# Kernel optimization log

Measured on AMD Instinct MI355X. Metric: run time of the kernel, lower is better.

Reference implementation:

```python
"""Hybrid bidirectional encoder trunk, DEPTH layers, parallel head groups (Hymba-style).

Each layer:
  h = RMSNorm(x)
  [q | k | v | gu | gv] = h @ w_in              (one combined input projection)
  group A (windowed GQA): per-head QK RMSNorm, rotary (theta 1e4, full head dim),
      each token attends to keys with |i-j| <= 128, softmax with a learned per-head
      sink logit in the denominator; evaluated in banded 128-query blocks.
  group B (chunked spatial gating): gu, gv -> GELU; LayerNorm(gv); within chunks of
      128 positions f = W_s[h] @ gv + b_s[h] (full 128x128, bidirectional); out = gu * f
  mix = concat(RMSNorm(attn_out), RMSNorm(sgu_out)) @ w_o ; x = x + mix
  x = x + W_down( silu(g) * u ),  [g | u] = DWConv3_centred( RMSNorm(x) @ w_up )
Inputs: x (BATCH, SEQ, D_MODEL) float32 plus per-layer parameters stacked over DEPTH.
Output: (BATCH, SEQ, D_MODEL).
"""
import jax, jax.numpy as jnp
from jax import lax

D_MODEL = 2048
BATCH = 8
SEQ = 2048
DEPTH = 2

HEAD_DIM = 128
ATTN_WIDTH = D_MODEL // 2
N_Q_HEADS = ATTN_WIDTH // HEAD_DIM
N_KV_HEADS = max(1, N_Q_HEADS // 4)
GQA_GROUP = N_Q_HEADS // N_KV_HEADS
KV_WIDTH = N_KV_HEADS * HEAD_DIM
WINDOW = 128
BLOCK = 128
GMLP_WIDTH = D_MODEL - ATTN_WIDTH
GMLP_HEAD_DIM = 128
N_GMLP_HEADS = GMLP_WIDTH // GMLP_HEAD_DIM
CHUNK = 128
IN_WIDTH = ATTN_WIDTH + 2 * KV_WIDTH + 2 * GMLP_WIDTH
D_FF = 5632
CONV_WIDTH = 3
ROPE_THETA = 10000.0
EPS = 1e-6
MASK_VALUE = -1e30


def rms_norm(x, g):
    xf = x.astype(jnp.float32)
    y = xf * lax.rsqrt(jnp.mean(xf * xf, axis=-1, keepdims=True) + EPS)
    return (y * g.astype(jnp.float32)).astype(x.dtype)


def layer_norm(x, g, b):
    xf = x.astype(jnp.float32)
    mu = jnp.mean(xf, axis=-1, keepdims=True)
    xc = xf - mu
    y = xc * lax.rsqrt(jnp.mean(xc * xc, axis=-1, keepdims=True) + EPS)
    return (y * g.astype(jnp.float32) + b.astype(jnp.float32)).astype(x.dtype)


def rope_tables(seq):
    inv_freq = ROPE_THETA ** (-jnp.arange(0, HEAD_DIM, 2, dtype=jnp.float32) / HEAD_DIM)
    ang = jnp.arange(seq, dtype=jnp.float32)[:, None] * inv_freq[None, :]
    return jnp.cos(ang), jnp.sin(ang)


def apply_rope(x, cos, sin):
    xf = x.astype(jnp.float32)
    x1, x2 = jnp.split(xf, 2, axis=-1)
    c = cos[None, :, None, :]
    s = sin[None, :, None, :]
    return jnp.concatenate([x1 * c - x2 * s, x2 * c + x1 * s], axis=-1).astype(x.dtype)


def banded_window_attention(q, k, v, sink):
    B, S, _, D = q.shape
    nb = S // BLOCK
    qb = q.reshape(B, nb, BLOCK, N_KV_HEADS, GQA_GROUP, D)

    def band(t):
        tp = jnp.pad(t, ((0, 0), (BLOCK, BLOCK), (0, 0), (0, 0)))
        tp = tp.reshape(B, nb + 2, BLOCK, N_KV_HEADS, D)
        return jnp.concatenate([tp[:, :-2], tp[:, 1:-1], tp[:, 2:]], axis=2)

    kb, vb = band(k), band(v)
    s = jnp.einsum('bnqhgd,bnkhd->bnhgqk', qb, kb).astype(jnp.float32) * (D ** -0.5)
    blk = jnp.arange(nb)[:, None, None]
    q_pos = blk * BLOCK + jnp.arange(BLOCK)[None, :, None]
    k_pos = blk * BLOCK - BLOCK + jnp.arange(3 * BLOCK)[None, None, :]
    valid = (jnp.abs(k_pos - q_pos) <= WINDOW) & (k_pos >= 0) & (k_pos < S)
    s = jnp.where(valid[None, :, None, None], s, MASK_VALUE)
    sk = sink.astype(jnp.float32).reshape(N_KV_HEADS, GQA_GROUP)[None, None, :, :, None, None]
    m = jnp.maximum(jnp.max(s, axis=-1, keepdims=True), sk)
    p = jnp.exp(s - m)
    probs = p / (jnp.sum(p, axis=-1, keepdims=True) + jnp.exp(sk - m))
    out = jnp.einsum('bnhgqk,bnkhd->bnqhgd', probs.astype(v.dtype), vb)
    return out.reshape(B, S, N_Q_HEADS * D)


def chunked_spatial_gating(u, v, ln_g, ln_b, w_s, b_s):
    B, S, _ = u.shape
    nc = S // CHUNK
    vn = layer_norm(v, ln_g, ln_b).reshape(B, nc, CHUNK, N_GMLP_HEADS, GMLP_HEAD_DIM)
    f = jnp.einsum('hpq,bcqhd->bcphd', w_s, vn) + b_s.T[None, None, :, :, None]
    return u * f.reshape(B, S, GMLP_WIDTH)


def depthwise_conv_centred(h, w, b):
    S = h.shape[1]
    half = CONV_WIDTH // 2
    hp = jnp.pad(h, ((0, 0), (half, half), (0, 0)))
    out = b
    for t in range(CONV_WIDTH):
        out = out + hp[:, t:t + S] * w[t]
    return out


def conv_gated_ffn(h, w_up, conv_w, conv_b, w_down):
    a = depthwise_conv_centred(h @ w_up, conv_w, conv_b)
    g, u = jnp.split(a, 2, axis=-1)
    return (jax.nn.silu(g) * u) @ w_down


def setup_inputs(seed: int = 0) -> dict:
    key = jax.random.key(seed)
    ks = jax.random.split(key, 20)
    f32 = jnp.float32
    nrm = lambda k, shape, scale: jax.random.normal(k, shape, f32) * scale
    res_scale = (2.0 * DEPTH) ** -0.5
    return {
        "x": jax.random.normal(ks[0], (BATCH, SEQ, D_MODEL), f32),
        "norm1_g": 1.0 + nrm(ks[1], (DEPTH, D_MODEL), 0.02),
        "w_in": nrm(ks[2], (DEPTH, D_MODEL, IN_WIDTH), D_MODEL ** -0.5),
        "q_norm_g": 1.0 + nrm(ks[3], (DEPTH, HEAD_DIM), 0.02),
        "k_norm_g": 1.0 + nrm(ks[4], (DEPTH, HEAD_DIM), 0.02),
        "sink": nrm(ks[5], (DEPTH, N_Q_HEADS), 0.5),
        "sgu_ln_g": 1.0 + nrm(ks[6], (DEPTH, GMLP_WIDTH), 0.02),
        "sgu_ln_b": nrm(ks[7], (DEPTH, GMLP_WIDTH), 0.02),
        "w_s": nrm(ks[8], (DEPTH, N_GMLP_HEADS, CHUNK, CHUNK), 0.5 * CHUNK ** -0.5),
        "b_s": 1.0 + nrm(ks[9], (DEPTH, N_GMLP_HEADS, CHUNK), 0.02),
        "attn_out_g": 1.0 + nrm(ks[10], (DEPTH, ATTN_WIDTH), 0.02),
        "sgu_out_g": 1.0 + nrm(ks[11], (DEPTH, GMLP_WIDTH), 0.02),
        "w_o": nrm(ks[12], (DEPTH, D_MODEL, D_MODEL), D_MODEL ** -0.5 * res_scale),
        "norm2_g": 1.0 + nrm(ks[13], (DEPTH, D_MODEL), 0.02),
        "w_up": nrm(ks[14], (DEPTH, D_MODEL, 2 * D_FF), D_MODEL ** -0.5),
        "conv_w": nrm(ks[15], (DEPTH, CONV_WIDTH, 2 * D_FF), CONV_WIDTH ** -0.5),
        "conv_b": nrm(ks[16], (DEPTH, 2 * D_FF), 0.01),
        "w_down": nrm(ks[17], (DEPTH, D_FF, D_MODEL), D_FF ** -0.5 * res_scale),
    }


def reference(x, norm1_g, w_in, q_norm_g, k_norm_g, sink, sgu_ln_g, sgu_ln_b, w_s, b_s,
              attn_out_g, sgu_out_g, w_o, norm2_g, w_up, conv_w, conv_b, w_down):
    B, S, _ = x.shape
    cos, sin = rope_tables(S)
    splits = [ATTN_WIDTH, ATTN_WIDTH + KV_WIDTH, ATTN_WIDTH + 2 * KV_WIDTH,
              ATTN_WIDTH + 2 * KV_WIDTH + GMLP_WIDTH]
    for l in range(DEPTH):
        h = rms_norm(x, norm1_g[l])
        q, k, v, gu, gv = jnp.split(h @ w_in[l], splits, axis=-1)
        q = apply_rope(rms_norm(q.reshape(B, S, N_Q_HEADS, HEAD_DIM), q_norm_g[l]), cos, sin)
        k = apply_rope(rms_norm(k.reshape(B, S, N_KV_HEADS, HEAD_DIM), k_norm_g[l]), cos, sin)
        v = v.reshape(B, S, N_KV_HEADS, HEAD_DIM)
        attn = banded_window_attention(q, k, v, sink[l])
        sgu = chunked_spatial_gating(jax.nn.gelu(gu), jax.nn.gelu(gv),
                                     sgu_ln_g[l], sgu_ln_b[l], w_s[l], b_s[l])
        mixed = jnp.concatenate([rms_norm(attn, attn_out_g[l]), rms_norm(sgu, sgu_out_g[l])], axis=-1)
        x = x + mixed @ w_o[l]
        x = x + conv_gated_ffn(rms_norm(x, norm2_g[l]), w_up[l], conv_w[l], conv_b[l], w_down[l])
    return x
```

## Files before the change

kernel.hip:

```cpp
#include <hip/hip_runtime.h>
#include <hip/hip_cooperative_groups.h>
#include <cstdio>
#include <cstdint>
namespace cg = cooperative_groups;

#define LAS __attribute__((address_space(3)))
typedef unsigned short bf16_t;
typedef short bf16x8 __attribute__((ext_vector_type(8)));
typedef short s16x4 __attribute__((ext_vector_type(4)));
typedef float f32x4 __attribute__((ext_vector_type(4)));
typedef float f32x2 __attribute__((ext_vector_type(2)));
typedef float f32x16 __attribute__((ext_vector_type(16)));
typedef unsigned u32x4 __attribute__((ext_vector_type(4)));
typedef unsigned u32x2 __attribute__((ext_vector_type(2)));
typedef __bf16 bf16x2_t __attribute__((ext_vector_type(2)));

constexpr int T = 16384, SEQ = 2048, DM = 2048, NIN = 3584, DFF = 5632, NUP = 11264, DEPTH = 2;
constexpr float EPS = 1e-6f;
constexpr float LOG2E = 1.4426950408889634f;

constexpr size_t SZ_WIN = (size_t)NIN * DM * 2, SZ_WO = (size_t)DM * DM * 2, SZ_WUP = (size_t)NUP * DM * 2, SZ_WDN = (size_t)DM * DFF * 2;
constexpr size_t OFF_WIN = 0;
constexpr size_t OFF_WO = OFF_WIN + DEPTH * SZ_WIN;
constexpr size_t OFF_WUP = OFF_WO + DEPTH * SZ_WO;
constexpr size_t OFF_WDN = OFF_WUP + DEPTH * SZ_WUP;
constexpr size_t OFF_WS = OFF_WDN + DEPTH * SZ_WDN;
constexpr size_t OFF_COS = OFF_WS + (size_t)DEPTH * 8 * 128 * 128 * 2;
constexpr size_t OFF_SIN = OFF_COS + (size_t)SEQ * 64 * 4;
constexpr size_t OFF_XB = OFF_SIN + (size_t)SEQ * 64 * 4;
constexpr size_t OFF_XSS = OFF_XB + (size_t)T * DM * 2;
constexpr size_t OFF_Q = OFF_XSS + (size_t)T * 32 * 4;
constexpr size_t OFF_K = OFF_Q + (size_t)T * 1024 * 2;
constexpr size_t OFF_V = OFF_K + (size_t)T * 256 * 2;
constexpr size_t OFF_GU = OFF_V + (size_t)T * 256 * 2;
constexpr size_t OFF_GV = OFF_GU + (size_t)T * 1024 * 2;
constexpr size_t OFF_MIX = OFF_GV + (size_t)T * 1024 * 2;
constexpr size_t OFF_QSS = OFF_MIX + (size_t)T * DM * 2;
constexpr size_t OFF_KSS = OFF_QSS + (size_t)T * 32 * 4;
constexpr size_t OFF_GVS = OFF_KSS + (size_t)T * 8 * 4;
constexpr size_t OFF_ACT = OFF_GVS + (size_t)T * 32 * 4;
constexpr size_t OFF_HALO = OFF_ACT + (size_t)T * DFF * 2;
constexpr size_t WS_END = OFF_HALO + (size_t)(T / 64 * 4) * NUP * 2;

constexpr int LDS_BYTES = 147456;

__device__ __forceinline__ unsigned cvt_pk_bf16(float lo, float hi) { f32x2 v = {lo, hi}; bf16x2_t b = __builtin_convertvector(v, bf16x2_t); return __builtin_bit_cast(unsigned, b); }
__device__ __forceinline__ float bf_lo(unsigned u) { return __uint_as_float(u << 16); }
__device__ __forceinline__ float bf_hi(unsigned u) { return __uint_as_float(u & 0xffff0000u); }
__device__ __forceinline__ float gelu_tanh(float x) {
    const float u = 0.7978845608028654f * (x + 0.044715f * x * x * x);
    const float e = __builtin_amdgcn_exp2f(-2.0f * LOG2E * u);
    return x * __builtin_amdgcn_rcpf(1.0f + e);
}
__device__ __forceinline__ float silu_f(float x) { const float e = __builtin_amdgcn_exp2f(-LOG2E * x); return x * __builtin_amdgcn_rcpf(1.0f + e); }
__device__ __forceinline__ float dot4(f32x4 a) { return (a.x * a.x + a.y * a.y) + (a.z * a.z + a.w * a.w); }
__device__ __forceinline__ float sum4(f32x4 a) { return (a.x + a.y) + (a.z + a.w); }
__device__ __forceinline__ int crow(int r, int hi) { return (r & 3) + 8 * (r >> 2) + 4 * hi; }
__device__ __forceinline__ float wave_sum(float v) {
#pragma unroll
    for (int o = 1; o < 64; o <<= 1) v += __shfl_xor(v, o);
    return v;
}

__device__ __forceinline__ float dpp_prev(float v) { return __int_as_float(__builtin_amdgcn_update_dpp(0, __float_as_int(v), 0x121, 0xF, 0xF, false)); }
__device__ __forceinline__ float dpp_next(float v) { return __int_as_float(__builtin_amdgcn_update_dpp(0, __float_as_int(v), 0x12F, 0xF, 0xF, false)); }

namespace pg8 {
constexpr int BM = 256, BK = 64, HALF = 128, HTB = HALF * BK * 2, STAGE_BYTES = 8 * HTB, NXCD = 8, WGM = 8;
__host__ __device__ __forceinline__ int lds_byte(int r, int c) { const int st = (r >> 4) * 2 + (c >> 5), rr = r & 15, cc = c & 31, ob = rr * 64 + cc * 2; return st * 1024 + (ob ^ (((ob >> 9) & 1) << 5)); }
__host__ __device__ __forceinline__ void stage_rc(int b, int& R, int& C) { const int st = b / 1024, sb = b % 1024, swz = sb ^ (((sb >> 9) & 1) << 5); R = (st >> 1) * 16 + swz / 64; C = (st & 1) * 32 + (swz % 64) / 2; }
__host__ __device__ __forceinline__ int perm32(int rho) { const int n = rho >> 4, i = rho & 15; return 8 * (i >> 2) + 4 * n + (i & 3); }
struct Unit { int pm, pn; };
struct Gemm { const bf16_t* A; const bf16_t* Bt; int M, N, K; };
struct StaticOrder {
    int nM, nN, nwg, G, c;
    __host__ __device__ void init(int M, int N, int G_, int c_) { nM = M / BM; nN = N / BM; nwg = nM * nN; G = G_; c = c_; }
    __host__ __device__ bool next(int i, Unit& u) const {
        const long L = (long)i * G + c; if (L >= nwg) return false;
        int wgid = (int)L; { const int q = nwg / NXCD, r = nwg % NXCD, xcd = wgid % NXCD, off = wgid / NXCD; wgid = (xcd < r ? xcd * (q + 1) : r * (q + 1) + (xcd - r) * q) + off; }
        const int nig = WGM * nN, gid = wgid / nig, fm = gid * WGM, gsz = (nM - fm) < WGM ? (nM - fm) : WGM;
        u.pm = fm + ((wgid % nig) % gsz); u.pn = (wgid % nig) / gsz; return true;
    }
};

template <class Epi, class Sched>
__device__ __forceinline__ void gemm_phase(LAS unsigned char* lds, const Gemm g, const Sched& S, const Epi& E) {
    int tid = threadIdx.x; asm volatile("" : "+v"(tid));
    const int wid = __builtin_amdgcn_readfirstlane(tid >> 6), lane = tid & 63, wr = wid >> 2, wc = wid & 3, fr = lane & 15, fq = lane >> 4;
    const int K = g.K, nt = K / BK;
    unsigned voffA[2], voffB[2];
#pragma unroll
    for (int i = 0; i < 2; ++i) { int R, C; stage_rc(tid * 16 + i * 8192, R, C); const int Rb = (R & ~31) + perm32(R & 31);
        voffA[i] = (unsigned)(R * K + C) * 2u; voffB[i] = (unsigned)(Rb * K + C) * 2u; }
    const size_t kstep = (size_t)(BK * 2);
    const size_t hstep = (size_t)HALF * K * 2;
    const size_t tstep = 2 * hstep;
    const unsigned ldsw = (unsigned)wid * 1024u;
    const int aoff = lds_byte(wr * 64 + fr, fq * 8), boff = lds_byte(wc * 32 + fr, fq * 8);
#define PG8_SA(b, h) (((b) * 2 + (h)) * HTB)
#define PG8_SB(b, h) ((4 + (b) * 2 + (h)) * HTB)
#define PG8_STAGE(bufoff, gbase, voff) do { _Pragma("unroll") for (int _i = 0; _i < 2; ++_i) \
        __builtin_amdgcn_global_load_lds((const unsigned*)((const char*)(gbase) + (voff)[_i]), (LAS unsigned*)(lds + (bufoff) + ldsw + _i * 8192), 16, 0, 0); } while (0)
#define PG8_LDA(dst, b, h) do { _Pragma("unroll") for (int m = 0; m < 4; ++m) _Pragma("unroll") for (int k = 0; k < 2; ++k) dst[m][k] = *(const LAS bf16x8*)(lds + PG8_SA(b, h) + aoff + m * 2048 + k * 1024); } while (0)
#define PG8_LDB(dst, b, h) do { _Pragma("unroll") for (int n = 0; n < 2; ++n) _Pragma("unroll") for (int k = 0; k < 2; ++k) dst[n][k] = *(const LAS bf16x8*)(lds + PG8_SB(b, h) + boff + n * 2048 + k * 1024); } while (0)
#define PG8_MMA(ai, bj, At, Bt) do { __builtin_amdgcn_s_setprio(1); _Pragma("unroll") for (int m = 0; m < 4; ++m) _Pragma("unroll") for (int n = 0; n < 2; ++n) _Pragma("unroll") for (int k = 0; k < 2; ++k) \
        acc[ai][bj][m][n] = __builtin_amdgcn_mfma_f32_16x16x32_bf16(Bt[n][k], At[m][k], acc[ai][bj][m][n], 0, 0, 0); __builtin_amdgcn_s_setprio(0); } while (0)
#define PG8_WAIT_V(n) asm volatile("s_waitcnt vmcnt(" #n ")" ::: "memory")
#define PG8_WAIT_L(n) asm volatile("s_waitcnt lgkmcnt(" #n ")" ::: "memory")
#define PG8_BAR __builtin_amdgcn_s_barrier()
#define PG8_SCHED __builtin_amdgcn_sched_barrier(0)
// ... 156 lines not shown

struct EpiRes {
    const float* base; float* out; bf16_t* xb; float* xss;
    __device__ __forceinline__ void operator()(const f32x4 (&acc)[2][2][4][2], const Unit& u, int wr, int wc, int fr, int fq) const {
        asm volatile("" : "+v"(fr), "+v"(fq));
        const int row0 = u.pm * 256 + wr * 64 + fr, col0 = u.pn * 256 + 32 * wc + 8 * fq;
#pragma unroll
        for (int ai = 0; ai < 2; ++ai)
#pragma unroll
            for (int m = 0; m < 4; ++m) {
                const int row = row0 + 128 * ai + 16 * m; float ss = 0.f;
#pragma unroll
                for (int bj = 0; bj < 2; ++bj) {
                    const size_t off = (size_t)row * DM + col0 + bj * 128;
                    const f32x4 b0 = *(const f32x4*)(base + off), b1 = *(const f32x4*)(base + off + 4);
                    const f32x4 o0 = b0 + acc[ai][bj][m][0], o1 = b1 + acc[ai][bj][m][1];
                    *(f32x4*)(out + off) = o0; *(f32x4*)(out + off + 4) = o1;
                    u32x4 w; w.x = cvt_pk_bf16(o0.x, o0.y); w.y = cvt_pk_bf16(o0.z, o0.w); w.z = cvt_pk_bf16(o1.x, o1.y); w.w = cvt_pk_bf16(o1.z, o1.w);
                    *(u32x4*)(xb + off) = w;
                    ss += dot4(o0) + dot4(o1);
                }
                ss += __shfl_xor(ss, 16); ss += __shfl_xor(ss, 32);
                if (fq == 0) xss[(size_t)row * 32 + u.pn * 4 + wc] = ss;
                asm volatile("" ::: "memory");
            }
    }
};

struct EpiUp {
    const float* xss; const float* cw; const float* cb; bf16_t* ACT; bf16_t* HALO;
    __device__ __forceinline__ void operator()(f32x4 (&acc)[2][2][4][2], const Unit& u, int wr, int wc, int fr, int fq) const {
        asm volatile("" : "+v"(fr), "+v"(fq));
        const int row0 = u.pm * 256 + wr * 64 + fr;
        float rr[2][4]; row_rstd(xss, row0, fq, rr);
        const int jg = u.pn * 128 + 32 * wc + 8 * fq;
#pragma unroll
        for (int ai = 0; ai < 2; ++ai)
#pragma unroll
            for (int m = 0; m < 4; ++m) {
                const float r = rr[ai][m];
#pragma unroll
                for (int bj = 0; bj < 2; ++bj) { acc[ai][bj][m][0] *= r; acc[ai][bj][m][1] *= r; }
                if (m == 0 || m == 3) {
                    const bool hal = (m == 0) ? (fr < 2) : (fr >= 14);
                    if (hal) {
                        const int row = row0 + 128 * ai + 16 * m;
                        const int hr = (row >> 6) * 4 + (m == 0 ? fr : fr - 12);
// ... 48 lines not shown
            for (int m = 0; m < 4; ++m) {
                const int row = row0 + 128 * ai + 16 * m;
                const bool edge = (m == 0 && fr == 0) || (m == 3 && fr == 15);
                if (!edge) {
                    const f32x4 v0 = acc[ai][0][m][0], v1 = acc[ai][0][m][1];
                    u32x4 w; w.x = cvt_pk_bf16(v0.x, v0.y); w.y = cvt_pk_bf16(v0.z, v0.w); w.z = cvt_pk_bf16(v1.x, v1.y); w.w = cvt_pk_bf16(v1.z, v1.w);
                    *(u32x4*)(ACT + (size_t)row * DFF + jg) = w;
                }
            }
    }
};

struct Args { const float* in[18]; float* out; unsigned char* ws; };

__device__ __forceinline__ int cmap_in(int n) {
    if (n >= 1280) return n;
    const int head = n >> 7, c = n & 127, g = c >> 3, j = c & 7;
    return head * 128 + ((j < 4) ? 4 * g + j : 64 + 4 * g + (j - 4));
}
__device__ __forceinline__ int cmap_up(int n) { const int pn = n >> 8, c = n & 255; return (c < 128) ? 128 * pn + c : DFF + 128 * pn + (c - 128); }

template <int MODE>
__device__ __forceinline__ void transpose_item(const float* W, int K, int N, bf16_t* WT, const float* gk, LAS float* scr, int item, int lane) {
    const int nblk = N / 32, kb = item / nblk, nb = item % nblk, k0 = 64 * kb, n0 = 32 * nb;
    const int nn = n0 + (lane & 31);
    const int sc = MODE == 1 ? cmap_in(nn) : (MODE == 2 ? cmap_up(nn) : nn);
#pragma unroll 8
    for (int i = 0; i < 32; ++i) { const int kk = 2 * i + (lane >> 5); float v = W[(size_t)(k0 + kk) * N + sc]; if (gk) v *= gk[k0 + kk]; scr[kk * 33 + (lane & 31)] = v; }
    asm volatile("s_waitcnt lgkmcnt(0)" ::: "memory");
    const int c = lane & 7;
#pragma unroll
    for (int j = 0; j < 4; ++j) { const int n = (lane >> 3) + 8 * j; const LAS float* s = scr + (8 * c) * 33 + n;
        u32x4 o; o.x = cvt_pk_bf16(s[0 * 33], s[1 * 33]); o.y = cvt_pk_bf16(s[2 * 33], s[3 * 33]); o.z = cvt_pk_bf16(s[4 * 33], s[5 * 33]); o.w = cvt_pk_bf16(s[6 * 33], s[7 * 33]);
        *(u32x4*)(WT + (size_t)(n0 + n) * K + k0 + 8 * c) = o; }
    asm volatile("s_waitcnt lgkmcnt(0)" ::: "memory");
}

__device__ __forceinline__ void prologue(const Args& a, LAS unsigned char* lds, int G) {
    int tid = threadIdx.x; asm volatile("" : "+v"(tid));
    const int lane = tid & 63, wave = tid >> 6;
    LAS float* scr = (LAS float*)(lds + wave * 16384);
    const int gw = blockIdx.x * 8 + wave, NGW = G * 8;
    unsigned char* ws = a.ws;
    constexpr int I_IN = (DM / 64) * (NIN / 32), I_O = (DM / 64) * (DM / 32), I_UP = (DM / 64) * (NUP / 32), I_DN = (DFF / 64) * (DM / 32);
    constexpr int I_L = I_IN + I_O + I_UP + I_DN;
    for (int it = gw; it < DEPTH * I_L; it += NGW) {
        const int l = it / I_L; int r = it % I_L;
        if (r < I_IN) { transpose_item<1>(a.in[2] + (size_t)l * DM * NIN, DM, NIN, (bf16_t*)(ws + OFF_WIN + l * SZ_WIN), a.in[1] + l * DM, scr, r, lane); continue; } r -= I_IN;
        if (r < I_O) {
            const int kb = r / (DM / 32); const float* gk = (kb < 16) ? (a.in[10] + l * 1024) : (a.in[11] + l * 1024 - 1024);
            transpose_item<0>(a.in[12] + (size_t)l * DM * DM, DM, DM, (bf16_t*)(ws + OFF_WO + l * SZ_WO), gk, scr, r, lane); continue; } r -= I_O;
        if (r < I_UP) { transpose_item<2>(a.in[14] + (size_t)l * DM * NUP, DM, NUP, (bf16_t*)(ws + OFF_WUP + l * SZ_WUP), a.in[13] + l * DM, scr, r, lane); continue; } r -= I_UP;
        transpose_item<0>(a.in[17] + (size_t)l * DFF * DM, DFF, DM, (bf16_t*)(ws + OFF_WDN + l * SZ_WDN), nullptr, scr, r, lane);
    }
    {
        const float* x = a.in[0]; bf16_t* xb = (bf16_t*)(ws + OFF_XB); float* xss = (float*)(ws + OFF_XSS);
        for (int m = gw; m < T; m += NGW) {
            const f32x4* xr = (const f32x4*)(x + (size_t)m * DM) + lane; float s = 0.f;
            u32x2* o8 = (u32x2*)(xb + (size_t)m * DM) + lane;
#pragma unroll
            for (int j = 0; j < 8; ++j) { const f32x4 v = xr[64 * j]; s += dot4(v); u32x2 w; w.x = cvt_pk_bf16(v.x, v.y); w.y = cvt_pk_bf16(v.z, v.w); o8[64 * j] = w; }
            s = wave_sum(s);
            if (lane < 32) xss[(size_t)m * 32 + lane] = (lane == 0) ? s : 0.f;
        }
    }
    {
        float* cosT = (float*)(ws + OFF_COS); float* sinT = (float*)(ws + OFF_SIN);
        for (int i = blockIdx.x * 512 + tid; i < SEQ * 64; i += G * 512) {
            const int pos = i >> 6, k = i & 63;
            const float inv = (float)exp2(-(double)k * (13.287712379549449 / 64.0));
            const float ang = (float)pos * inv;
            double rev = (double)ang * 0.15915494309189535; rev -= rint(rev);
            const float fr = (float)rev;
            cosT[i] = __builtin_amdgcn_cosf(fr); sinT[i] = __builtin_amdgcn_sinf(fr);
        }
    }
    {
        const float* wsrc = a.in[8]; bf16_t* wd = (bf16_t*)(ws + OFF_WS);
        for (int i = blockIdx.x * 512 + tid; i < DEPTH * 8 * 128 * 128 / 4; i += G * 512) {
            const f32x4 v = *((const f32x4*)wsrc + i); u32x2 w; w.x = cvt_pk_bf16(v.x, v.y); w.y = cvt_pk_bf16(v.z, v.w); *((u32x2*)wd + i) = w;
        }
    }
}

__device__ __forceinline__ s16x4 vtr(const LAS unsigned char* p) { typedef short v4i16_t __attribute__((ext_vector_type(4))); return __builtin_bit_cast(s16x4, __builtin_amdgcn_ds_read_tr16_b64_v4i16((LAS v4i16_t*)p)); }
#define MFMA32(a, b, c) __builtin_amdgcn_mfma_f32_32x32x16_bf16((a), (b), (c), 0, 0, 0)

constexpr int AT_KROW = 272, AT_VROW = 288, AT_KSZ = 32 * AT_KROW, AT_VSZ = 32 * AT_VROW, AT_BUF = 2 * AT_KSZ + 2 * AT_VSZ;
constexpr int AT_RED = 2 * AT_BUF;

__device__ __forceinline__ void attn_unit(LAS unsigned char* lds, int unit, const float* sinkl, const bf16_t* Q, const bf16_t* K, const bf16_t* V, const float* qss, const float* kss, bf16_t* MIX) {
    int tid = threadIdx.x; asm volatile("" : "+v"(tid));
    const int lane = tid & 63, wid = __builtin_amdgcn_readfirstlane(tid >> 6), qi = lane & 31, hh = lane >> 5;
    const int b = unit >> 6, qb = unit & 63, q0 = qb * 32;
    const size_t rowbase = (size_t)b * SEQ;
    const int hq = wid, kvh = wid >> 2;
    const size_t qrow = rowbase + q0 + qi;
    bf16x8 qf[8];
    { const bf16_t* qp = Q + qrow * 1024 + hq * 128 + 8 * hh;
#pragma unroll
      for (int s = 0; s < 8; ++s) qf[s] = *(const bf16x8*)(qp + 16 * s); }
    const f32x4 qs = *(const f32x4*)(qss + (qrow * 8 + hq) * 4);
    const float rq = rsqrtf(sum4(qs) * (1.0f / 128.0f) + EPS);
    const float sc = rq * 0.08838834764831845f * LOG2E;
    const float sk = sinkl[hq] * LOG2E;
    float m_run = sk, l_run = (hh == 0) ? 1.f : 0.f;
    f32x16 o[4];
#pragma unroll
    for (int c = 0; c < 4; ++c)
#pragma unroll
        for (int i = 0; i < 16; ++i) o[c][i] = 0.f;
    int kb_lo = 0, kb_hi = 8;
    if (qb < 4) kb_lo = 4 - qb;
    if (qb > 59) kb_hi = 67 - qb;
    const int skey = tid >> 4, spart = tid & 15;
// ... 75 lines not shown
#pragma unroll
        for (int i = 0; i < 16; ++i) { o[c][i] *= inv; ss += o[c][i] * o[c][i]; }
    ss += __shfl_xor(ss, 32);
    LAS float* red = (LAS float*)(lds + AT_RED);
    if (hh == 0) red[hq * 32 + qi] = ss;
    __syncthreads();
    float tot = 0.f;
#pragma unroll
    for (int h = 0; h < 8; ++h) tot += red[h * 32 + qi];
    const float ra = rsqrtf(tot * (1.0f / 1024.0f) + EPS);
    bf16_t* op = MIX + qrow * DM + hq * 128;
#pragma unroll
    for (int c = 0; c < 4; ++c)
#pragma unroll
        for (int g = 0; g < 4; ++g) {
            u32x2 w; w.x = cvt_pk_bf16(o[c][4 * g] * ra, o[c][4 * g + 1] * ra); w.y = cvt_pk_bf16(o[c][4 * g + 2] * ra, o[c][4 * g + 3] * ra);
            *(u32x2*)(op + 32 * c + 8 * g + 4 * hh) = w;
        }
    __syncthreads();
}

constexpr int SG_ROW = 288, SG_BUF = 128 * SG_ROW, SG_STAT = 2 * SG_BUF, SG_RED = SG_STAT + 128 * 8;
__device__ __forceinline__ void sgu_unit(LAS unsigned char* lds, int unit, const bf16_t* GU, const bf16_t* GV, const float* gvs, const float* lng, const float* lnb,
                                         const bf16_t* WS, const float* bs, bf16_t* MIX) {
    int tid = threadIdx.x; asm volatile("" : "+v"(tid));
    const int lane = tid & 63, wid = __builtin_amdgcn_readfirstlane(tid >> 6), pi = lane & 31, hh = lane >> 5;
    const int bc = unit >> 1, ph = unit & 1;
    const size_t rowbase = (size_t)bc * 128;
    LAS f32x2* stat = (LAS f32x2*)(lds + SG_STAT);
    if (tid < 128) {
        const f32x4* p = (const f32x4*)(gvs + (rowbase + tid) * 32);
        float s1 = 0.f, s2 = 0.f;
#pragma unroll
        for (int i = 0; i < 8; ++i) { const f32x4 v = p[i]; s1 += v.x + v.z; s2 += v.y + v.w; }
        const float mu = s1 * (1.0f / 1024.0f);
        const float var = s2 * (1.0f / 1024.0f) - mu * mu;
        stat[tid] = (f32x2){mu, rsqrtf(fmaxf(var, 0.f) + EPS)};
    }
    __syncthreads();
    const int psub = wid & 1, dsub = wid >> 1;
    const int spart = tid & 15;
    const int prow = ph * 64 + psub * 32 + pi;
    const int trq = (lane & 15) >> 2, trp = lane & 3, blk = (lane >> 4) & 1;
    f32x16 acc[8];
#pragma unroll
    for (int h = 0; h < 8; ++h) {
#pragma unroll
        for (int i = 0; i < 16; ++i) acc[h][i] = 0.f;
// ... 34 lines not shown
            acc[h][4 * g + 0] = bf_lo(gu.x) * (acc[h][4 * g + 0] + bb); acc[h][4 * g + 1] = bf_hi(gu.x) * (acc[h][4 * g + 1] + bb);
            acc[h][4 * g + 2] = bf_lo(gu.y) * (acc[h][4 * g + 2] + bb); acc[h][4 * g + 3] = bf_hi(gu.y) * (acc[h][4 * g + 3] + bb);
        }
#pragma unroll
        for (int i = 0; i < 16; ++i) ss += acc[h][i] * acc[h][i];
    }
    ss += __shfl_xor(ss, 32);
    LAS float* red = (LAS float*)(lds + SG_RED);
    if (hh == 0) red[dsub * 64 + psub * 32 + pi] = ss;
    __syncthreads();
    const float tot = (red[psub * 32 + pi] + red[64 + psub * 32 + pi]) + (red[128 + psub * 32 + pi] + red[192 + psub * 32 + pi]);
    const float rs = rsqrtf(tot * (1.0f / 1024.0f) + EPS);
    bf16_t* op = MIX + orow * DM + 1024 + 32 * dsub;
#pragma unroll
    for (int h = 0; h < 8; ++h)
#pragma unroll
        for (int g = 0; g < 4; ++g) {
            u32x2 w; w.x = cvt_pk_bf16(acc[h][4 * g] * rs, acc[h][4 * g + 1] * rs); w.y = cvt_pk_bf16(acc[h][4 * g + 2] * rs, acc[h][4 * g + 3] * rs);
            *(u32x2*)(op + h * 128 + 8 * g + 4 * hh) = w;
        }
    __syncthreads();
}

__device__ __forceinline__ void fixup_phase(const bf16_t* HALO, const float* cw, const float* cb, bf16_t* ACT, int G) {
    constexpr int CH = DFF / 8;
    const int total = (T / 64) * 2 * CH;
    int tid = threadIdx.x; asm volatile("" : "+v"(tid));
    for (int it = blockIdx.x * 512 + tid; it < total; it += G * 512) {
        const int ch = it % CH, br = it / CH, sl = br >> 1, side = br & 1;
        const int row = sl * 64 + (side ? 63 : 0), pos = row & (SEQ - 1);
        const int j = ch * 8;
        const bf16_t* hc = HALO + (size_t)(4 * sl + (side ? 3 : 0)) * NUP;
        const bf16_t* hp = side ? HALO + (size_t)(4 * sl + 2) * NUP : (pos == 0 ? nullptr : HALO + (size_t)(4 * (sl - 1) + 3) * NUP);
        const bf16_t* hn = side ? (pos == SEQ - 1 ? nullptr : HALO + (size_t)(4 * (sl + 1)) * NUP) : HALO + (size_t)(4 * sl + 1) * NUP;
        float a[2][8];
#pragma unroll
        for (int gu = 0; gu < 2; ++gu) {
            const int col = gu * DFF + j;
            const u32x4 z = {0u, 0u, 0u, 0u};
            const u32x4 vc = *(const u32x4*)(hc + col), vp = hp ? *(const u32x4*)(hp + col) : z, vn = hn ? *(const u32x4*)(hn + col) : z;
#pragma unroll
            for (int e = 0; e < 4; ++e) {
                const int c0 = col + 2 * e;
                a[gu][2 * e] = cb[c0] + cw[c0] * bf_lo(vp[e]) + cw[NUP + c0] * bf_lo(vc[e]) + cw[2 * NUP + c0] * bf_lo(vn[e]);
                a[gu][2 * e + 1] = cb[c0 + 1] + cw[c0 + 1] * bf_hi(vp[e]) + cw[NUP + c0 + 1] * bf_hi(vc[e]) + cw[2 * NUP + c0 + 1] * bf_hi(vn[e]);
            }
        }
        u32x4 w;
        w.x = cvt_pk_bf16(silu_f(a[0][0]) * a[1][0], silu_f(a[0][1]) * a[1][1]); w.y = cvt_pk_bf16(silu_f(a[0][2]) * a[1][2], silu_f(a[0][3]) * a[1][3]);
        w.z = cvt_pk_bf16(silu_f(a[0][4]) * a[1][4], silu_f(a[0][5]) * a[1][5]); w.w = cvt_pk_bf16(silu_f(a[0][6]) * a[1][6], silu_f(a[0][7]) * a[1][7]);
        *(u32x4*)(ACT + (size_t)row * DFF + j) = w;
    }
}

typedef const __attribute__((address_space(4))) Args* ArgsP;
#define FRESH_ARGS() ArgsP ap = (ArgsP)__builtin_amdgcn_kernarg_segment_ptr(); asm volatile("" : "+s"(ap)); unsigned char* ws = ap->ws; const int G = gridDim.x, bx = blockIdx.x
__global__ void __launch_bounds__(512, 2) fwd_megakernel(Args a_unused) {
    extern __shared__ __attribute__((aligned(16))) unsigned char lds_raw[];
    LAS unsigned char* lds = (LAS unsigned char*)lds_raw;
    cg::grid_group grid = cg::this_grid();
    {
        FRESH_ARGS();
        Args a;
#pragma unroll
        for (int i = 0; i < 18; ++i) a.in[i] = ap->in[i];
        a.out = ap->out; a.ws = ws;
        prologue(a, lds, G);
    }
    grid.sync();

    for (int l = 0; l < DEPTH; ++l) {
        {
            FRESH_ARGS();
            pg8::Gemm g{(const bf16_t*)(ws + OFF_XB), (const bf16_t*)(ws + OFF_WIN + l * SZ_WIN), T, NIN, DM}; pg8::StaticOrder S; S.init(T, NIN, G, bx);
            EpiIn E{(const float*)(ws + OFF_XSS), ap->in[3] + l * 128, ap->in[4] + l * 128, (const float*)(ws + OFF_COS), (const float*)(ws + OFF_SIN),
                    (bf16_t*)(ws + OFF_Q), (bf16_t*)(ws + OFF_K), (bf16_t*)(ws + OFF_V), (bf16_t*)(ws + OFF_GU), (bf16_t*)(ws + OFF_GV),
                    (float*)(ws + OFF_QSS), (float*)(ws + OFF_KSS), (float*)(ws + OFF_GVS)};
            pg8::gemm_phase(lds, g, S, E);
        }
        grid.sync();
        {
            FRESH_ARGS();
            for (int u = bx; u < 512; u += G) attn_unit(lds, u, ap->in[5] + l * 8, (const bf16_t*)(ws + OFF_Q), (const bf16_t*)(ws + OFF_K), (const bf16_t*)(ws + OFF_V),
                                                        (const float*)(ws + OFF_QSS), (const float*)(ws + OFF_KSS), (bf16_t*)(ws + OFF_MIX));
        }
        {
            FRESH_ARGS();
            for (int u = bx; u < 256; u += G) sgu_unit(lds, u, (const bf16_t*)(ws + OFF_GU), (const bf16_t*)(ws + OFF_GV), (const float*)(ws + OFF_GVS), ap->in[6] + l * 1024, ap->in[7] + l * 1024,
                                                       (const bf16_t*)(ws + OFF_WS) + (size_t)l * 8 * 128 * 128, ap->in[9] + l * 1024, (bf16_t*)(ws + OFF_MIX));
        }
        grid.sync();
        {
            FRESH_ARGS();
            pg8::Gemm g{(const bf16_t*)(ws + OFF_MIX), (const bf16_t*)(ws + OFF_WO + l * SZ_WO), T, DM, DM}; pg8::StaticOrder S; S.init(T, DM, G, bx);
            EpiRes E{l == 0 ? ap->in[0] : ap->out, ap->out, (bf16_t*)(ws + OFF_XB), (float*)(ws + OFF_XSS)};
            pg8::gemm_phase(lds, g, S, E);
        }
        grid.sync();
        {
            FRESH_ARGS();
            pg8::Gemm g{(const bf16_t*)(ws + OFF_XB), (const bf16_t*)(ws + OFF_WUP + l * SZ_WUP), T, NUP, DM}; pg8::StaticOrder S; S.init(T, NUP, G, bx);
            EpiUp E{(const float*)(ws + OFF_XSS), ap->in[15] + (size_t)l * 3 * NUP, ap->in[16] + (size_t)l * NUP, (bf16_t*)(ws + OFF_ACT), (bf16_t*)(ws + OFF_HALO)};
            pg8::gemm_phase(lds, g, S, E);
        }
        grid.sync();
        {
            FRESH_ARGS();
            fixup_phase((const bf16_t*)(ws + OFF_HALO), ap->in[15] + (size_t)l * 3 * NUP, ap->in[16] + (size_t)l * NUP, (bf16_t*)(ws + OFF_ACT), G);
        }
        grid.sync();
        {
            FRESH_ARGS();
            pg8::Gemm g{(const bf16_t*)(ws + OFF_ACT), (const bf16_t*)(ws + OFF_WDN + l * SZ_WDN), T, DM, DFF}; pg8::StaticOrder S; S.init(T, DM, G, bx);
            EpiRes E{ap->out, ap->out, (bf16_t*)(ws + OFF_XB), (float*)(ws + OFF_XSS)};
            pg8::gemm_phase(lds, g, S, E);
        }
        if (l + 1 < DEPTH) grid.sync();
    }
}

extern "C" void kernel_launch(void* const* d_in, const int* in_sizes, int n_in, void* d_out, int out_size, void* d_ws, size_t ws_size, hipStream_t stream) {
    static int grid = 0;
    if (grid == 0) {
        if (n_in != 18 || out_size != T * DM || ws_size < WS_END) { fprintf(stderr, "kernel_launch: unexpected problem (n_in %d, out %d, ws %zu < %zu)\n", n_in, out_size, ws_size, (size_t)WS_END); grid = -1; return; }
        int dev = 0, cus = 0, per_cu = 0;
        hipGetDevice(&dev);
        hipDeviceGetAttribute(&cus, hipDeviceAttributeMultiprocessorCount, dev);
        hipFuncSetAttribute((const void*)fwd_megakernel, hipFuncAttributeMaxDynamicSharedMemorySize, LDS_BYTES);
        hipOccupancyMaxActiveBlocksPerMultiprocessor(&per_cu, (const void*)fwd_megakernel, 512, LDS_BYTES);
        if (per_cu < 1) per_cu = 1;
        grid = cus * per_cu;
        (void)hipGetLastError();
    }
    if (grid < 0) return;
    Args a{};
    for (int i = 0; i < 18; ++i) a.in[i] = (const float*)d_in[i];
    a.out = (float*)d_out; a.ws = (unsigned char*)d_ws;
    void* args[] = {&a};
    hipError_t e = hipLaunchCooperativeKernel((const void*)fwd_megakernel, dim3(grid), dim3(512), args, LDS_BYTES, stream);
    if (e != hipSuccess) fprintf(stderr, "cooperative launch failed: %s (grid %d)\n", hipGetErrorString(e), grid);
}
```

Before: 3.778 ms.

## Replace grid.sync with hierarchical XCD-aware barrier and widen prologue transposes

Most grid-wide cooperative syncs are replaced with a custom two-level barrier. Blocks first gather per XCD through atomic counters, then one leader per XCD synchronises at the top level, which aims to cut barrier latency and cross-die atomic traffic. The weight-transpose prologue moves to 64x64 tiles with vectorised float4 loads, and the x-to-bf16 conversion processes two rows per wave. The barrier needs a memset of the control area before each launch and has timeout fallbacks, which risks correctness or hangs if the counters misbehave.

```diff
diff --git a/kernel.hip b/kernel.hip
--- a/kernel.hip
+++ b/kernel.hip
@@ -40,7 +40,9 @@
 constexpr size_t OFF_GVS = OFF_KSS + (size_t)T * 8 * 4;
 constexpr size_t OFF_ACT = OFF_GVS + (size_t)T * 32 * 4;
 constexpr size_t OFF_HALO = OFF_ACT + (size_t)T * DFF * 2;
-constexpr size_t WS_END = OFF_HALO + (size_t)(T / 64 * 4) * NUP * 2;
+constexpr size_t OFF_CTL = OFF_HALO + (size_t)(T / 64 * 4) * NUP * 2;
+constexpr size_t CTL_BYTES = 16384;
+constexpr size_t WS_END = OFF_CTL + CTL_BYTES;
 
 constexpr int LDS_BYTES = 147456;
 
@@ -64,6 +66,9 @@
 
 __device__ __forceinline__ float dpp_prev(float v) { return __int_as_float(__builtin_amdgcn_update_dpp(0, __float_as_int(v), 0x121, 0xF, 0xF, false)); }
 __device__ __forceinline__ float dpp_next(float v) { return __int_as_float(__builtin_amdgcn_update_dpp(0, __float_as_int(v), 0x12F, 0xF, 0xF, false)); }
+
+__device__ __forceinline__ int lane_id_fresh() { int l; asm volatile("v_mbcnt_lo_u32_b32 %0, -1, 0\n\tv_mbcnt_hi_u32_b32 %0, -1, %0" : "=v"(l)); return l; }
+__device__ __forceinline__ int fresh_tid(int wv) { return wv * 64 + lane_id_fresh(); }
 
 namespace pg8 {
 constexpr int BM = 256, BK = 64, HALF = 128, HTB = HALF * BK * 2, STAGE_BYTES = 8 * HTB, NXCD = 8, WGM = 8;
@@ -84,8 +89,8 @@
 };
 
 template <class Epi, class Sched>
-__device__ __forceinline__ void gemm_phase(LAS unsigned char* lds, const Gemm g, const Sched& S, const Epi& E) {
-    int tid = threadIdx.x; asm volatile("" : "+v"(tid));
+__device__ __forceinline__ void gemm_phase(LAS unsigned char* lds, const Gemm g, const Sched& S, const Epi& E, int wv) {
+    const int tid = fresh_tid(wv);
     const int wid = __builtin_amdgcn_readfirstlane(tid >> 6), lane = tid & 63, wr = wid >> 2, wc = wid & 3, fr = lane & 15, fq = lane >> 4;
     const int K = g.K, nt = K / BK;
     unsigned voffA[2], voffB[2];
@@ -288,7 +293,7 @@
                 }
                 ss += __shfl_xor(ss, 16); ss += __shfl_xor(ss, 32);
                 if (fq == 0) xss[(size_t)row * 32 + u.pn * 4 + wc] = ss;
-                asm volatile("" ::: "memory");
+                if (m == 3) asm volatile("" ::: "memory");
             }
     }
 };
@@ -383,46 +388,63 @@
 
 template <int MODE>
 __device__ __forceinline__ void transpose_item(const float* W, int K, int N, bf16_t* WT, const float* gk, LAS float* scr, int item, int lane) {
-    const int nblk = N / 32, kb = item / nblk, nb = item % nblk, k0 = 64 * kb, n0 = 32 * nb;
-    const int nn = n0 + (lane & 31);
+    const int nblk = N / 64, kb = item / nblk, nb = item % nblk, k0 = 64 * kb, n0 = 64 * nb;
+    const int c4 = lane & 15, r4 = lane >> 4;
+    const int nn = n0 + 4 * c4;
     const int sc = MODE == 1 ? cmap_in(nn) : (MODE == 2 ? cmap_up(nn) : nn);
-#pragma unroll 8
-    for (int i = 0; i < 32; ++i) { const int kk = 2 * i + (lane >> 5); float v = W[(size_t)(k0 + kk) * N + sc]; if (gk) v *= gk[k0 + kk]; scr[kk * 33 + (lane & 31)] = v; }
+    f32x4 v[16];
+    const float* src = W + (size_t)(k0 + r4) * N + sc;
+#pragma unroll
+    for (int i = 0; i < 16; ++i) v[i] = *(const f32x4*)(src + (size_t)(4 * i) * N);
+    if (gk) {
+#pragma unroll
+        for (int i = 0; i < 16; ++i) v[i] *= gk[k0 + 4 * i + r4];
+    }
+#pragma unroll
+    for (int i = 0; i < 16; ++i) { LAS float* d = scr + (4 * i + r4) * 65 + 4 * c4; d[0] = v[i].x; d[1] = v[i].y; d[2] = v[i].z; d[3] = v[i].w; }
     asm volatile("s_waitcnt lgkmcnt(0)" ::: "memory");
     const int c = lane & 7;
 #pragma unroll
-    for (int j = 0; j < 4; ++j) { const int n = (lane >> 3) + 8 * j; const LAS float* s = scr + (8 * c) * 33 + n;
-        u32x4 o; o.x = cvt_pk_bf16(s[0 * 33], s[1 * 33]); o.y = cvt_pk_bf16(s[2 * 33], s[3 * 33]); o.z = cvt_pk_bf16(s[4 * 33], s[5 * 33]); o.w = cvt_pk_bf16(s[6 * 33], s[7 * 33]);
+    for (int j = 0; j < 8; ++j) { const int n = (lane >> 3) + 8 * j; const LAS float* p = scr + (8 * c) * 65 + n;
+        u32x4 o; o.x = cvt_pk_bf16(p[0 * 65], p[1 * 65]); o.y = cvt_pk_bf16(p[2 * 65], p[3 * 65]); o.z = cvt_pk_bf16(p[4 * 65], p[5 * 65]); o.w = cvt_pk_bf16(p[6 * 65], p[7 * 65]);
         *(u32x4*)(WT + (size_t)(n0 + n) * K + k0 + 8 * c) = o; }
     asm volatile("s_waitcnt lgkmcnt(0)" ::: "memory");
 }
 
-__device__ __forceinline__ void prologue(const Args& a, LAS unsigned char* lds, int G) {
-    int tid = threadIdx.x; asm volatile("" : "+v"(tid));
+__device__ __forceinline__ void prologue(const Args& a, LAS unsigned char* lds, int G, int wv) {
+    const int tid = fresh_tid(wv);
     const int lane = tid & 63, wave = tid >> 6;
-    LAS float* scr = (LAS float*)(lds + wave * 16384);
+    LAS float* scr = (LAS float*)(lds + wave * 16640);
     const int gw = blockIdx.x * 8 + wave, NGW = G * 8;
     unsigned char* ws = a.ws;
-    constexpr int I_IN = (DM / 64) * (NIN / 32), I_O = (DM / 64) * (DM / 32), I_UP = (DM / 64) * (NUP / 32), I_DN = (DFF / 64) * (DM / 32);
+    constexpr int I_IN = (DM / 64) * (NIN / 64), I_O = (DM / 64) * (DM / 64), I_UP = (DM / 64) * (NUP / 64), I_DN = (DFF / 64) * (DM / 64);
     constexpr int I_L = I_IN + I_O + I_UP + I_DN;
     for (int it = gw; it < DEPTH * I_L; it += NGW) {
         const int l = it / I_L; int r = it % I_L;
         if (r < I_IN) { transpose_item<1>(a.in[2] + (size_t)l * DM * NIN, DM, NIN, (bf16_t*)(ws + OFF_WIN + l * SZ_WIN), a.in[1] + l * DM, scr, r, lane); continue; } r -= I_IN;
         if (r < I_O) {
-            const int kb = r / (DM / 32); const float* gk = (kb < 16) ? (a.in[10] + l * 1024) : (a.in[11] + l * 1024 - 1024);
+            const int kb = r / (DM / 64); const float* gk = (kb < 16) ? (a.in[10] + l * 1024) : (a.in[11] + l * 1024 - 1024);
             transpose_item<0>(a.in[12] + (size_t)l * DM * DM, DM, DM, (bf16_t*)(ws + OFF_WO + l * SZ_WO), gk, scr, r, lane); continue; } r -= I_O;
         if (r < I_UP) { transpose_item<2>(a.in[14] + (size_t)l * DM * NUP, DM, NUP, (bf16_t*)(ws + OFF_WUP + l * SZ_WUP), a.in[13] + l * DM, scr, r, lane); continue; } r -= I_UP;
         transpose_item<0>(a.in[17] + (size_t)l * DFF * DM, DFF, DM, (bf16_t*)(ws + OFF_WDN + l * SZ_WDN), nullptr, scr, r, lane);
     }
     {
         const float* x = a.in[0]; bf16_t* xb = (bf16_t*)(ws + OFF_XB); float* xss = (float*)(ws + OFF_XSS);
-        for (int m = gw; m < T; m += NGW) {
-            const f32x4* xr = (const f32x4*)(x + (size_t)m * DM) + lane; float s = 0.f;
-            u32x2* o8 = (u32x2*)(xb + (size_t)m * DM) + lane;
-#pragma unroll
-            for (int j = 0; j < 8; ++j) { const f32x4 v = xr[64 * j]; s += dot4(v); u32x2 w; w.x = cvt_pk_bf16(v.x, v.y); w.y = cvt_pk_bf16(v.z, v.w); o8[64 * j] = w; }
-            s = wave_sum(s);
-            if (lane < 32) xss[(size_t)m * 32 + lane] = (lane == 0) ? s : 0.f;
+        for (int m = gw; m < T; m += 2 * NGW) {
+            const int m2 = m + NGW;
+            const bool has2 = m2 < T;
+            const f32x4* xr = (const f32x4*)(x + (size_t)m * DM) + lane; const f32x4* xr2 = (const f32x4*)(x + (size_t)(has2 ? m2 : m) * DM) + lane;
+            f32x4 va[8], vb[8];
+#pragma unroll
+            for (int j = 0; j < 8; ++j) { va[j] = xr[64 * j]; vb[j] = xr2[64 * j]; }
+            float s = 0.f, s2 = 0.f;
+            u32x2* o8 = (u32x2*)(xb + (size_t)m * DM) + lane; u32x2* o82 = (u32x2*)(xb + (size_t)(has2 ? m2 : m) * DM) + lane;
+#pragma unroll
+            for (int j = 0; j < 8; ++j) { s += dot4(va[j]); s2 += dot4(vb[j]);
+                u32x2 w; w.x = cvt_pk_bf16(va[j].x, va[j].y); w.y = cvt_pk_bf16(va[j].z, va[j].w); o8[64 * j] = w;
+                u32x2 w2; w2.x = cvt_pk_bf16(vb[j].x, vb[j].y); w2.y = cvt_pk_bf16(vb[j].z, vb[j].w); if (has2) o82[64 * j] = w2; }
+            s = wave_sum(s); s2 = wave_sum(s2);
+            if (lane < 32) { xss[(size_t)m * 32 + lane] = (lane == 0) ? s : 0.f; if (has2) xss[(size_t)m2 * 32 + lane] = (lane == 0) ? s2 : 0.f; }
         }
     }
     {
@@ -450,8 +472,8 @@
 constexpr int AT_KROW = 272, AT_VROW = 288, AT_KSZ = 32 * AT_KROW, AT_VSZ = 32 * AT_VROW, AT_BUF = 2 * AT_KSZ + 2 * AT_VSZ;
 constexpr int AT_RED = 2 * AT_BUF;
 
-__device__ __forceinline__ void attn_unit(LAS unsigned char* lds, int unit, const float* sinkl, const bf16_t* Q, const bf16_t* K, const bf16_t* V, const float* qss, const float* kss, bf16_t* MIX) {
-    int tid = threadIdx.x; asm volatile("" : "+v"(tid));
+__device__ __forceinline__ void attn_unit(LAS unsigned char* lds, int unit, const float* sinkl, const bf16_t* Q, const bf16_t* K, const bf16_t* V, const float* qss, const float* kss, bf16_t* MIX, int wv) {
+    const int tid = fresh_tid(wv);
     const int lane = tid & 63, wid = __builtin_amdgcn_readfirstlane(tid >> 6), qi = lane & 31, hh = lane >> 5;
     const int b = unit >> 6, qb = unit & 63, q0 = qb * 32;
     const size_t rowbase = (size_t)b * SEQ;
@@ -573,8 +595,8 @@
 
 constexpr int SG_ROW = 288, SG_BUF = 128 * SG_ROW, SG_STAT = 2 * SG_BUF, SG_RED = SG_STAT + 128 * 8;
 __device__ __forceinline__ void sgu_unit(LAS unsigned char* lds, int unit, const bf16_t* GU, const bf16_t* GV, const float* gvs, const float* lng, const float* lnb,
-                                         const bf16_t* WS, const float* bs, bf16_t* MIX) {
-    int tid = threadIdx.x; asm volatile("" : "+v"(tid));
+                                         const bf16_t* WS, const float* bs, bf16_t* MIX, int wv) {
+    const int tid = fresh_tid(wv);
     const int lane = tid & 63, wid = __builtin_amdgcn_readfirstlane(tid >> 6), pi = lane & 31, hh = lane >> 5;
     const int bc = unit >> 1, ph = unit & 1;
     const size_t rowbase = (size_t)bc * 128;
@@ -655,10 +677,10 @@
     __syncthreads();
 }
 
-__device__ __forceinline__ void fixup_phase(const bf16_t* HALO, const float* cw, const float* cb, bf16_t* ACT, int G) {
+__device__ __forceinline__ void fixup_phase(const bf16_t* HALO, const float* cw, const float* cb, bf16_t* ACT, int G, int wv) {
     constexpr int CH = DFF / 8;
     const int total = (T / 64) * 2 * CH;
-    int tid = threadIdx.x; asm volatile("" : "+v"(tid));
+    const int tid = fresh_tid(wv);
     for (int it = blockIdx.x * 512 + tid; it < total; it += G * 512) {
         const int ch = it % CH, br = it / CH, sl = br >> 1, side = br & 1;
         const int row = sl * 64 + (side ? 63 : 0), pos = row & (SEQ - 1);
@@ -686,19 +708,90 @@
     }
 }
 
+
+#define XB_TMO      128
+#define XB_XCNT(j)  (256  + 64 * (j))
+#define XB_XSUB(j)  (1280 + 64 * (j))
+#define XB_XGEN(j)  (2304 + 64 * (j))
+#define XB_TOP      3328
+#define XB_TOPGEN   3392
+#define XCD_BAR_WORDS 3456
+#define XB_SPIN_CAP (1u << 18)
+__device__ __forceinline__ unsigned xb_ld(unsigned* p)              { return __hip_atomic_load(p, __ATOMIC_RELAXED, __HIP_MEMORY_SCOPE_AGENT); }
+__device__ __forceinline__ unsigned xb_add(unsigned* p, unsigned v) { return __hip_atomic_fetch_add(p, v, __ATOMIC_RELAXED, __HIP_MEMORY_SCOPE_AGENT); }
+__device__ __forceinline__ unsigned xb_xcc_id() { return (unsigned)__builtin_amdgcn_s_getreg((3 << 11) | 20) & 0xFu; }
+#define XB_SPIN(cond, bar) do { unsigned _sp = 0; while (cond) { __builtin_amdgcn_s_sleep(1); \
+    if ((++_sp & 255u) == 0u) { if (xb_ld(&(bar)[XB_TMO])) break; if (_sp > XB_SPIN_CAP) { atomicAdd(&(bar)[XB_TMO], 1u); break; } } } } while (0)
+struct XcdBarrier { unsigned* bar; unsigned x; volatile LAS unsigned* st; };
+__device__ __forceinline__ XcdBarrier xcd_barrier_post(unsigned* bar, volatile LAS unsigned* st) {
+    XcdBarrier b; b.bar = bar; b.x = xb_xcc_id(); b.st = st;
+    if (threadIdx.x == 0) (void)xb_add(&bar[XB_XCNT(b.x)], 1u);
+    return b;
+}
+__device__ __forceinline__ void xcd_barrier_complete(unsigned* bar, unsigned x, unsigned& nloc, unsigned& nx) {
+    const unsigned G = gridDim.x * gridDim.y * gridDim.z;
+    unsigned sum, cnt, mine, sp = 0u;
+    for (;;) {
+        sum = 0u; cnt = 0u; mine = 0u;
+#pragma unroll
+        for (unsigned j = 0; j < 16; ++j) { const unsigned c = xb_ld(&bar[XB_XCNT(j)]); sum += c; cnt += (c > 0u) ? 1u : 0u; mine = (j == x) ? c : mine; }
+        if (sum == G) break;
+        __builtin_amdgcn_s_sleep(1);
+        if ((++sp & 255u) == 0u) { if (xb_ld(&bar[XB_TMO])) break; if (sp > XB_SPIN_CAP) { atomicAdd(&bar[XB_TMO], 1u); break; } }
+    }
+    nloc = mine > 0u ? mine : 1u; nx = cnt > 0u ? cnt : 1u;
+}
+__device__ __forceinline__ void xcd_barrier(const XcdBarrier& b) {
+    asm volatile("s_waitcnt vmcnt(0)" ::: "memory");
+    __syncthreads();
+    const unsigned lane = (unsigned)lane_id_fresh();
+    bool leader = false;
+    if (lane == 0) { const unsigned t = __hip_atomic_fetch_add((LAS unsigned*)(b.st + 2), 1u, __ATOMIC_RELAXED, __HIP_MEMORY_SCOPE_WORKGROUP); leader = (t & 7u) == 0u; }
+    if (leader) {
+        unsigned* bar = b.bar; unsigned x = b.x; asm volatile("" : "+s"(x));
+        __builtin_amdgcn_s_waitcnt(0);
+        unsigned nloc = b.st[0], nx = b.st[1];
+        if (nloc == 0u) { xcd_barrier_complete(bar, x, nloc, nx); b.st[0] = nloc; b.st[1] = nx; }
+        const unsigned old = xb_add(&bar[XB_XSUB(x)], 1u);
+        const unsigned gen = old / nloc;
+        if (old + 1u == (gen + 1u) * nloc) {
+            __builtin_amdgcn_fence(__ATOMIC_RELEASE, "agent");
+            asm volatile("s_waitcnt vmcnt(0)" ::: "memory");
+            const unsigned og = xb_add(&bar[XB_TOP], 1u);
+            const unsigned tg = og / nx;
+            if (og + 1u == (tg + 1u) * nx) xb_add(&bar[XB_TOPGEN], 1u);
+            else XB_SPIN(xb_ld(&bar[XB_TOPGEN]) == tg, bar);
+            __builtin_amdgcn_fence(__ATOMIC_ACQUIRE, "agent");
+            xb_add(&bar[XB_XGEN(x)], 1u);
+            asm volatile("s_waitcnt vmcnt(0)" ::: "memory");
+        } else {
+            XB_SPIN(xb_ld(&bar[XB_XGEN(x)]) == gen, bar);
+            __builtin_amdgcn_fence(__ATOMIC_ACQUIRE, "agent");
+            asm volatile("s_waitcnt vmcnt(0)" ::: "memory");
+        }
+    }
+    __syncthreads();
+}
+
 typedef const __attribute__((address_space(4))) Args* ArgsP;
 #define FRESH_ARGS() ArgsP ap = (ArgsP)__builtin_amdgcn_kernarg_segment_ptr(); asm volatile("" : "+s"(ap)); unsigned char* ws = ap->ws; const int G = gridDim.x, bx = blockIdx.x
 __global__ void __launch_bounds__(512, 2) fwd_megakernel(Args a_unused) {
     extern __shared__ __attribute__((aligned(16))) unsigned char lds_raw[];
     LAS unsigned char* lds = (LAS unsigned char*)lds_raw;
     cg::grid_group grid = cg::this_grid();
+    const int wv = __builtin_amdgcn_readfirstlane(threadIdx.x >> 6);
+    volatile LAS unsigned* bst = (volatile LAS unsigned*)(lds + LDS_BYTES - 16);
+    if (threadIdx.x < 4) bst[threadIdx.x] = 0u;
+    __syncthreads();
+    XcdBarrier xbar;
+    { FRESH_ARGS(); xbar = xcd_barrier_post((unsigned*)(ws + OFF_CTL), bst); (void)G; (void)bx; }
     {
         FRESH_ARGS();
         Args a;
 #pragma unroll
         for (int i = 0; i < 18; ++i) a.in[i] = ap->in[i];
         a.out = ap->out; a.ws = ws;
-        prologue(a, lds, G);
+        prologue(a, lds, G, wv);
     }
     grid.sync();
 
@@ -709,46 +802,46 @@
             EpiIn E{(const float*)(ws + OFF_XSS), ap->in[3] + l * 128, ap->in[4] + l * 128, (const float*)(ws + OFF_COS), (const float*)(ws + OFF_SIN),
                     (bf16_t*)(ws + OFF_Q), (bf16_t*)(ws + OFF_K), (bf16_t*)(ws + OFF_V), (bf16_t*)(ws + OFF_GU), (bf16_t*)(ws + OFF_GV),
                     (float*)(ws + OFF_QSS), (float*)(ws + OFF_KSS), (float*)(ws + OFF_GVS)};
-            pg8::gemm_phase(lds, g, S, E);
-        }
-        grid.sync();
+            pg8::gemm_phase(lds, g, S, E, wv);
+        }
+        xcd_barrier(xbar);
         {
             FRESH_ARGS();
             for (int u = bx; u < 512; u += G) attn_unit(lds, u, ap->in[5] + l * 8, (const bf16_t*)(ws + OFF_Q), (const bf16_t*)(ws + OFF_K), (const bf16_t*)(ws + OFF_V),
-                                                        (const float*)(ws + OFF_QSS), (const float*)(ws + OFF_KSS), (bf16_t*)(ws + OFF_MIX));
+                                                        (const float*)(ws + OFF_QSS), (const float*)(ws + OFF_KSS), (bf16_t*)(ws + OFF_MIX), wv);
         }
         {
             FRESH_ARGS();
             for (int u = bx; u < 256; u += G) sgu_unit(lds, u, (const bf16_t*)(ws + OFF_GU), (const bf16_t*)(ws + OFF_GV), (const float*)(ws + OFF_GVS), ap->in[6] + l * 1024, ap->in[7] + l * 1024,
-                                                       (const bf16_t*)(ws + OFF_WS) + (size_t)l * 8 * 128 * 128, ap->in[9] + l * 1024, (bf16_t*)(ws + OFF_MIX));
-        }
-        grid.sync();
+                                                       (const bf16_t*)(ws + OFF_WS) + (size_t)l * 8 * 128 * 128, ap->in[9] + l * 1024, (bf16_t*)(ws + OFF_MIX), wv);
+        }
+        xcd_barrier(xbar);
         {
             FRESH_ARGS();
             pg8::Gemm g{(const bf16_t*)(ws + OFF_MIX), (const bf16_t*)(ws + OFF_WO + l * SZ_WO), T, DM, DM}; pg8::StaticOrder S; S.init(T, DM, G, bx);
             EpiRes E{l == 0 ? ap->in[0] : ap->out, ap->out, (bf16_t*)(ws + OFF_XB), (float*)(ws + OFF_XSS)};
-            pg8::gemm_phase(lds, g, S, E);
-        }
-        grid.sync();
+            pg8::gemm_phase(lds, g, S, E, wv);
+        }
+        xcd_barrier(xbar);
         {
             FRESH_ARGS();
             pg8::Gemm g{(const bf16_t*)(ws + OFF_XB), (const bf16_t*)(ws + OFF_WUP + l * SZ_WUP), T, NUP, DM}; pg8::StaticOrder S; S.init(T, NUP, G, bx);
             EpiUp E{(const float*)(ws + OFF_XSS), ap->in[15] + (size_t)l * 3 * NUP, ap->in[16] + (size_t)l * NUP, (bf16_t*)(ws + OFF_ACT), (bf16_t*)(ws + OFF_HALO)};
-            pg8::gemm_phase(lds, g, S, E);
-        }
-        grid.sync();
+            pg8::gemm_phase(lds, g, S, E, wv);
+        }
+        xcd_barrier(xbar);
         {
             FRESH_ARGS();
-            fixup_phase((const bf16_t*)(ws + OFF_HALO), ap->in[15] + (size_t)l * 3 * NUP, ap->in[16] + (size_t)l * NUP, (bf16_t*)(ws + OFF_ACT), G);
-        }
-        grid.sync();
+            fixup_phase((const bf16_t*)(ws + OFF_HALO), ap->in[15] + (size_t)l * 3 * NUP, ap->in[16] + (size_t)l * NUP, (bf16_t*)(ws + OFF_ACT), G, wv);
+        }
+        xcd_barrier(xbar);
         {
             FRESH_ARGS();
             pg8::Gemm g{(const bf16_t*)(ws + OFF_ACT), (const bf16_t*)(ws + OFF_WDN + l * SZ_WDN), T, DM, DFF}; pg8::StaticOrder S; S.init(T, DM, G, bx);
             EpiRes E{ap->out, ap->out, (bf16_t*)(ws + OFF_XB), (float*)(ws + OFF_XSS)};
-            pg8::gemm_phase(lds, g, S, E);
-        }
-        if (l + 1 < DEPTH) grid.sync();
+            pg8::gemm_phase(lds, g, S, E, wv);
+        }
+        if (l + 1 < DEPTH) xcd_barrier(xbar);
     }
 }
 
@@ -769,6 +862,7 @@
     Args a{};
     for (int i = 0; i < 18; ++i) a.in[i] = (const float*)d_in[i];
     a.out = (float*)d_out; a.ws = (unsigned char*)d_ws;
+    (void)hipMemsetAsync((unsigned char*)d_ws + OFF_CTL, 0, CTL_BYTES, stream);
     void* args[] = {&a};
     hipError_t e = hipLaunchCooperativeKernel((const void*)fwd_megakernel, dim3(grid), dim3(512), args, LDS_BYTES, stream);
     if (e != hipSuccess) fprintf(stderr, "cooperative launch failed: %s (grid %d)\n", hipGetErrorString(e), grid);
```

After: 3.331 ms. 11.8% less time.
